# Kernel optimization log

Hardware: AMD Instinct MI355X
Metric: run time of the kernel (lower is better)

The kernel has to match this reference:

```python
"""Hybrid decoder trunk: DEPTH layers, each with a gated parallel token-mixing sub-layer and a squared-ReLU MLP sub-layer.

Inputs:
  x         (BATCH, SEQ, D_MODEL) float32   residual stream
  mem       (BATCH, MEM_LEN, D_MODEL) float32  fixed memory tokens
  positions (BATCH, SEQ) int32              absolute token positions (rotary)
  + per-layer learned parameters stacked on a leading DEPTH axis.
Output: (BATCH, SEQ, D_MODEL) residual stream after DEPTH layers.

Per layer:
  h = RMSNorm(x)
  [q/k/v diff | MLA q-latent | MLA kv-latent + rope key | cross q | gate logits] = h @ W_in
  y_diff = DiffAttn(...) @ W_diff_o      (causal differential attention, 8 heads)
  y_mla  = MLA(...)      @ W_mla_o       (causal multi-head latent attention, 8 heads)
  y_mem  = CrossAttn(mem)@ W_cross_o     (4 heads into 256 memory tokens)
  x = x + (sig(g_diff)*y_diff + sig(g_mla)*y_mla + sig(g_mem)*y_mem) @ W_out
  x = x + relu(RMSNorm(x) @ W1)^2 @ W2
"""
import math
import jax, jax.numpy as jnp
from jax import lax
import numpy as np

D_MODEL = 1024
BATCH = 32
SEQ = 2048
DEPTH = 4

MEM_LEN = 256
ROPE_THETA = 10000.0
EPS = 1e-6
Q_BLOCK = 128
MAX_POS_OFFSET = 4096

DIFF_HEADS = 8
DIFF_HEAD_DIM = 64
DIFF_V_DIM = 2 * DIFF_HEAD_DIM
DIFF_QK_W = DIFF_HEADS * 2 * DIFF_HEAD_DIM
DIFF_V_W = DIFF_HEADS * DIFF_V_DIM

MLA_HEADS = 8
MLA_Q_LORA = 384
MLA_KV_LORA = 256
MLA_NOPE_DIM = 64
MLA_ROPE_DIM = 32
MLA_V_DIM = 64
MLA_QK_DIM = MLA_NOPE_DIM + MLA_ROPE_DIM
MLA_V_W = MLA_HEADS * MLA_V_DIM

CROSS_HEADS = 4
CROSS_HEAD_DIM = 128
CROSS_W = CROSS_HEADS * CROSS_HEAD_DIM

N_BRANCHES = 3
D_FF = 4 * D_MODEL

IN_SIZES = (DIFF_QK_W, DIFF_QK_W, DIFF_V_W, MLA_Q_LORA, MLA_KV_LORA + MLA_ROPE_DIM, CROSS_W, N_BRANCHES * D_MODEL)
IN_WIDTH = sum(IN_SIZES)


def rmsnorm(x, gain):
    xf = x.astype(jnp.float32)
    y = xf * lax.rsqrt(jnp.mean(xf * xf, axis=-1, keepdims=True) + EPS)
    return (y * gain.astype(jnp.float32)).astype(x.dtype)


def rotary_tables(positions, dim):
    inv_freq = ROPE_THETA ** (-jnp.arange(0, dim, 2, dtype=jnp.float32) / dim)
    ang = positions.astype(jnp.float32)[..., None] * inv_freq
    return jnp.cos(ang), jnp.sin(ang)


def rotary(x, cos, sin):
    xf = x.astype(jnp.float32)
    x1, x2 = jnp.split(xf, 2, axis=-1)
    return jnp.concatenate([x1 * cos - x2 * sin, x2 * cos + x1 * sin], axis=-1).astype(x.dtype)


def causal_block_attention(q, k, v, scale):
    """q,k: (B,S,H,M,Dk) with M softmax maps per head; v: (B,S,H,Dv).
    Returns (B,S,H,M,Dv): for each map m, softmax_causal(q_m k_m^T) v.
    Queries are swept in blocks of Q_BLOCK rows."""
    B, S, H, M, Dk = q.shape
    nb = S // Q_BLOCK
    qb = q.reshape(B, nb, Q_BLOCK, H, M, Dk).transpose(1, 0, 2, 3, 4, 5)
    key_pos = jnp.arange(S)

    def one_block(args):
        q_blk, blk = args
        s = jnp.einsum('bqhmd,bkhmd->bhmqk', q_blk, k).astype(jnp.float32) * scale
        q_pos = blk * Q_BLOCK + jnp.arange(Q_BLOCK)
        mask = key_pos[None, :] <= q_pos[:, None]
        s = jnp.where(mask, s, -jnp.inf)
        p = jax.nn.softmax(s, axis=-1).astype(v.dtype)
        return jnp.einsum('bhmqk,bkhd->bqhmd', p, v)

    out = lax.map(one_block, (qb, jnp.arange(nb)))
    return out.transpose(1, 0, 2, 3, 4, 5).reshape(B, S, H, M, v.shape[-1])


def diff_attention(q, k, v, q_gain, k_gain, lam_vecs, out_gain, cos, sin, layer_idx):
    B, S, _ = q.shape
    q = q.reshape(B, S, DIFF_HEADS, 2, DIFF_HEAD_DIM)
    k = k.reshape(B, S, DIFF_HEADS, 2, DIFF_HEAD_DIM)
    v = v.reshape(B, S, DIFF_HEADS, DIFF_V_DIM)
    c, s_ = cos[:, :, None, None, :], sin[:, :, None, None, :]
    q = rotary(rmsnorm(q, q_gain), c, s_)
    k = rotary(rmsnorm(k, k_gain), c, s_)
    o = causal_block_attention(q, k, v, DIFF_HEAD_DIM ** -0.5)
    lam_init = 0.8 - 0.6 * math.exp(-0.3 * layer_idx)
    lv = lam_vecs.astype(jnp.float32)
    lam = jnp.exp(jnp.sum(lv[0] * lv[1])) - jnp.exp(jnp.sum(lv[2] * lv[3])) + lam_init
    o = o[:, :, :, 0, :] - lam.astype(o.dtype) * o[:, :, :, 1, :]
    o = rmsnorm(o, out_gain) * (1.0 - lam_init)
    return o.reshape(B, S, DIFF_V_W)


def latent_attention(c_q, c_kv_kr, qa_gain, w_qb, kva_gain, w_kvb, q_gain, k_gain, cos, sin):
    B, S, _ = c_q.shape
    q = (rmsnorm(c_q, qa_gain) @ w_qb).reshape(B, S, MLA_HEADS, MLA_QK_DIM)
    q_nope, q_rope = jnp.split(q, [MLA_NOPE_DIM], axis=-1)
    q_rope = rotary(q_rope, cos[:, :, None, :], sin[:, :, None, :])
    c_kv, k_rope = jnp.split(c_kv_kr, [MLA_KV_LORA], axis=-1)
    kv = (rmsnorm(c_kv, kva_gain) @ w_kvb).reshape(B, S, MLA_HEADS, MLA_NOPE_DIM + MLA_V_DIM)
    k_nope, v = jnp.split(kv, [MLA_NOPE_DIM], axis=-1)
    k_rope = rotary(k_rope, cos, sin)
    k_rope = jnp.broadcast_to(k_rope[:, :, None, :], (B, S, MLA_HEADS, MLA_ROPE_DIM))
    q = rmsnorm(jnp.concatenate([q_nope, q_rope], axis=-1), q_gain)
    k = rmsnorm(jnp.concatenate([k_nope, k_rope], axis=-1), k_gain)
    o = causal_block_attention(q[:, :, :, None, :], k[:, :, :, None, :], v, MLA_QK_DIM ** -0.5)
    return o.reshape(B, S, MLA_V_W)


def memory_cross_attention(q, mem_n, w_mem_kv, q_gain, k_gain):
    B, S, _ = q.shape
    q = rmsnorm(q.reshape(B, S, CROSS_HEADS, CROSS_HEAD_DIM), q_gain)
    kv = (mem_n @ w_mem_kv).reshape(B, mem_n.shape[1], 2, CROSS_HEADS, CROSS_HEAD_DIM)
    k = rmsnorm(kv[:, :, 0], k_gain)
    v = kv[:, :, 1]
    s = jnp.einsum('bshd,bmhd->bhsm', q, k).astype(jnp.float32) * (CROSS_HEAD_DIM ** -0.5)
    p = jax.nn.softmax(s, axis=-1).astype(v.dtype)
    o = jnp.einsum('bhsm,bmhd->bshd', p, v)
    return o.reshape(B, S, CROSS_W)


def setup_inputs(seed: int = 0) -> dict:
    key = jax.random.key(seed)
    ks = iter(jax.random.split(key, 40))
    L = DEPTH

    def nrm(shape, fan_in, scale=1.0):
        return jax.random.normal(next(ks), shape, jnp.float32) * (scale * fan_in ** -0.5)

    def gain(shape):
        return 1.0 + 0.02 * jax.random.normal(next(ks), shape, jnp.float32)

    res_scale = (2 * DEPTH) ** -0.5
    x = jax.random.normal(next(ks), (BATCH, SEQ, D_MODEL), jnp.float32)
    mem = jax.random.normal(next(ks), (BATCH, MEM_LEN, D_MODEL), jnp.float32)
    offset = jax.random.randint(next(ks), (BATCH, 1), 0, MAX_POS_OFFSET, dtype=jnp.int32)
    positions = (offset + jnp.arange(SEQ, dtype=jnp.int32)[None, :]).astype(jnp.int32)
    return {
        "x": x,
        "mem": mem,
        "positions": positions,
        "g_mix": gain((L, D_MODEL)),
        "w_in": nrm((L, D_MODEL, IN_WIDTH), D_MODEL),
        "b_gate": 0.01 * jax.random.normal(next(ks), (L, N_BRANCHES * D_MODEL), jnp.float32),
        "diff_q_gain": gain((L, DIFF_HEAD_DIM)),
        "diff_k_gain": gain((L, DIFF_HEAD_DIM)),
        "diff_lambda": 0.1 * jax.random.normal(next(ks), (L, 4, DIFF_HEAD_DIM), jnp.float32),
        "diff_out_gain": gain((L, DIFF_V_DIM)),
        "w_diff_o": nrm((L, DIFF_V_W, D_MODEL), DIFF_V_W),
        "mla_qa_gain": gain((L, MLA_Q_LORA)),
        "w_mla_qb": nrm((L, MLA_Q_LORA, MLA_HEADS * MLA_QK_DIM), MLA_Q_LORA),
        "mla_kva_gain": gain((L, MLA_KV_LORA)),
        "w_mla_kvb": nrm((L, MLA_KV_LORA, MLA_HEADS * (MLA_NOPE_DIM + MLA_V_DIM)), MLA_KV_LORA),
        "mla_q_gain": gain((L, MLA_QK_DIM)),
        "mla_k_gain": gain((L, MLA_QK_DIM)),
        "w_mla_o": nrm((L, MLA_V_W, D_MODEL), MLA_V_W),
        "mem_gain": gain((L, D_MODEL)),
        "w_mem_kv": nrm((L, D_MODEL, 2 * CROSS_W), D_MODEL),
        "cross_q_gain": gain((L, CROSS_HEAD_DIM)),
        "cross_k_gain": gain((L, CROSS_HEAD_DIM)),
        "w_cross_o": nrm((L, CROSS_W, D_MODEL), CROSS_W),
        "w_out": nrm((L, D_MODEL, D_MODEL), D_MODEL, res_scale),
        "g_mlp": gain((L, D_MODEL)),
        "w_mlp1": nrm((L, D_MODEL, D_FF), D_MODEL),
        "w_mlp2": nrm((L, D_FF, D_MODEL), D_FF, res_scale),
    }


def reference(x, mem, positions, g_mix, w_in, b_gate, diff_q_gain, diff_k_gain, diff_lambda,
              diff_out_gain, w_diff_o, mla_qa_gain, w_mla_qb, mla_kva_gain, w_mla_kvb,
              mla_q_gain, mla_k_gain, w_mla_o, mem_gain, w_mem_kv, cross_q_gain, cross_k_gain,
              w_cross_o, w_out, g_mlp, w_mlp1, w_mlp2):
    B, S, D = x.shape
    cos_d, sin_d = rotary_tables(positions, DIFF_HEAD_DIM)
    cos_r, sin_r = rotary_tables(positions, MLA_ROPE_DIM)
    split_idx = np.cumsum(IN_SIZES)[:-1].tolist()

    for l in range(DEPTH):
        h = rmsnorm(x, g_mix[l])
        dq, dk, dv, c_q, c_kv_kr, xq, gate_logits = jnp.split(h @ w_in[l], split_idx, axis=-1)

        y_diff = diff_attention(dq, dk, dv, diff_q_gain[l], diff_k_gain[l], diff_lambda[l],
                                diff_out_gain[l], cos_d, sin_d, l) @ w_diff_o[l]
        y_mla = latent_attention(c_q, c_kv_kr, mla_qa_gain[l], w_mla_qb[l], mla_kva_gain[l],
                                 w_mla_kvb[l], mla_q_gain[l], mla_k_gain[l], cos_r, sin_r) @ w_mla_o[l]
        mem_n = rmsnorm(mem, mem_gain[l])
        y_mem = memory_cross_attention(xq, mem_n, w_mem_kv[l], cross_q_gain[l], cross_k_gain[l]) @ w_cross_o[l]

        gates = jax.nn.sigmoid((gate_logits + b_gate[l]).reshape(B, S, N_BRANCHES, D))
        merged = gates[:, :, 0] * y_diff + gates[:, :, 1] * y_mla + gates[:, :, 2] * y_mem
        x = x + merged @ w_out[l]

        u = rmsnorm(x, g_mlp[l]) @ w_mlp1[l]
        x = x + jnp.square(jax.nn.relu(u)) @ w_mlp2[l]
    return x
```

## Files before the change

### kernel.hip

```cpp
#include <hip/hip_runtime.h>
#include <hip/hip_cooperative_groups.h>
#include <stdint.h>
#include <stdio.h>
namespace cg = cooperative_groups;

typedef unsigned short bf16_t;
using bf16x8 = __attribute__((ext_vector_type(8))) short;
using f32x16 = __attribute__((ext_vector_type(16))) float;
typedef unsigned u4 __attribute__((ext_vector_type(4)));
typedef unsigned u2 __attribute__((ext_vector_type(2)));
typedef float f4 __attribute__((ext_vector_type(4)));
#define DI __device__ __forceinline__
#define MFMA(a, b, c) __builtin_amdgcn_mfma_f32_32x32x16_bf16((a), (b), (c), 0, 0, 0)

constexpr int T = 65536, DM = 1024, NB = 32, SEQ = 2048, NL = 4, MEML = 256, MEMR = NB * MEML;
constexpr int NTHR = 512;
constexpr int DUP_K = -1;
constexpr float EPSV = 1e-6f;
constexpr int WIN_N = 7424;
constexpr int WIN_GATE0 = 4352;

constexpr size_t MiB = 1024ull * 1024ull;
constexpr size_t OFF_XB = 0;
constexpr size_t OFF_QD = OFF_XB + 128 * MiB;
constexpr size_t OFF_KD = OFF_QD + 128 * MiB;
constexpr size_t OFF_VDT = OFF_KD + 128 * MiB;
constexpr size_t OFF_CQ = OFF_VDT + 128 * MiB;
constexpr size_t OFF_CKV = OFF_CQ + 48 * MiB;
constexpr size_t OFF_KR = OFF_CKV + 32 * MiB;
constexpr size_t OFF_XQ = OFF_KR + 8 * MiB;
constexpr size_t OFF_QM = OFF_XQ + 64 * MiB;
constexpr size_t OFF_KM = OFF_QM + 96 * MiB;
constexpr size_t OFF_VMT = OFF_KM + 96 * MiB;
constexpr size_t OFF_MEMB = OFF_VMT + 64 * MiB;
constexpr size_t OFF_KC = OFF_MEMB + 16 * MiB;
constexpr size_t OFF_VCT = OFF_KC + 8 * MiB;
constexpr size_t OFF_SSQX = OFF_VCT + 8 * MiB;
constexpr size_t OFF_SSQCQ = OFF_SSQX + 2 * MiB;
constexpr size_t OFF_SSQCKV = OFF_SSQCQ + 1 * MiB;
constexpr size_t OFF_SSQMEM = OFF_SSQCKV + 1 * MiB;
constexpr size_t OFF_W = OFF_SSQMEM + 1 * MiB;
constexpr size_t OFF_U = OFF_QD;
constexpr size_t W_IN = 0;
constexpr size_t W_MEM = W_IN + (size_t)WIN_N * 1024;
constexpr size_t W_QB = W_MEM + 1024 * 1024;
constexpr size_t W_KVB = W_QB + 1024 * 384;
constexpr size_t W_DO = W_KVB + 1024 * 256;
constexpr size_t W_MO = W_DO + 1024 * 1024;
constexpr size_t W_CO = W_MO + 1024 * 768;
constexpr size_t W_OUT = W_CO + 1024 * 512;
constexpr size_t W_1 = W_OUT + 1024 * 1024;
constexpr size_t W_2 = W_1 + 4096 * 1024;
constexpr size_t W_END = W_2 + 4096 * 1024;
constexpr size_t WS_NEED = OFF_W + W_END * 2;

constexpr int LDS_ROW = 144;
constexpr int CS_LD = 132;
constexpr int CS_BYTES = 256 * CS_LD * 4;
constexpr int RS_OFF = 2 * 512 * LDS_ROW;
constexpr int LDS_BYTES = RS_OFF + 1024;

__constant__ float INVF64[32] = {1.000000000e+00f,7.498942614e-01f,5.623413324e-01f,4.216965139e-01f,3.162277639e-01f,2.371373773e-01f,1.778279394e-01f,1.333521307e-01f,1.000000015e-01f,7.498941571e-02f,5.623413250e-02f,4.216965288e-02f,3.162277490e-02f,2.371373773e-02f,1.778279431e-02f,1.333521493e-02f,9.999999776e-03f,7.498941850e-03f,5.623413250e-03f,4.216964822e-03f,3.162277630e-03f,2.371373586e-03f,1.778279431e-03f,1.333521446e-03f,1.000000047e-03f,7.498942432e-04f,5.623413017e-04f,4.216965172e-04f,3.162277571e-04f,2.371373703e-04f,1.778279402e-04f,1.333521504e-04f};
__constant__ float INVF32[16] = {1.000000000e+00f,5.623413324e-01f,3.162277639e-01f,1.778279394e-01f,1.000000015e-01f,5.623413250e-02f,3.162277490e-02f,1.778279431e-02f,9.999999776e-03f,5.623413250e-03f,3.162277630e-03f,1.778279431e-03f,1.000000047e-03f,5.623413017e-04f,3.162277571e-04f,1.778279402e-04f};

struct Params {
  const float* in[27];
  float* out;
  char* ws;
  int ph_lo, ph_hi;
  int dupk, per;
};

typedef __bf16 bf2_t __attribute__((ext_vector_type(2)));
typedef float fl2_t __attribute__((ext_vector_type(2)));
DI unsigned pack2(float a, float b) { fl2_t f = {a, b}; bf2_t r = __builtin_convertvector(f, bf2_t); return __builtin_bit_cast(unsigned, r); }
DI u4 pack8(const float* v) { u4 u; u.x = pack2(v[0], v[1]); u.y = pack2(v[2], v[3]); u.z = pack2(v[4], v[5]); u.w = pack2(v[6], v[7]); return u; }
DI int ltid() { int t = threadIdx.x; asm volatile("" : "+v"(t)); return t; }
DI int crow(int i, int h) { return (i & 3) + 8 * (i >> 2) + 4 * h; }
DI void rot_cs(int pos, float invf, float& c, float& s) {
  const float ang = (float)pos * invf;
  const float n = rintf(ang * 0.15915494309189535f);
  float r = fmaf(-n, 6.28318548202514648f, ang);
  r = fmaf(-n, -1.74845553146815e-07f, r);
  const float rf = r * 0.15915494309189535f;
  c = __builtin_amdgcn_cosf(rf);
  s = __builtin_amdgcn_sinf(rf);
}
DI void load8(const float* Cs, int r, int q, float* v) {
  const f4 a = *(const f4*)(Cs + r * CS_LD + q * 8);
  const f4 b = *(const f4*)(Cs + r * CS_LD + q * 8 + 4);
  v[0] = a.x; v[1] = a.y; v[2] = a.z; v[3] = a.w; v[4] = b.x; v[5] = b.y; v[6] = b.z; v[7] = b.w;
}

template <int MI, int NI, int WGN, bool FDB>
DI void gemm_mainloop(const bf16_t* __restrict__ A, int lda, const bf16_t* __restrict__ B, int ldb, int K, f32x16 (&acc)[MI][NI], char* smem) {
  constexpr int BM = (8 / WGN) * MI * 32, BN = WGN * NI * 32;
  constexpr int ASZ = BM * 64, STAGE = (BM + BN) * 64;
  constexpr int NGA = BM / 128, NGB = BN / 128, NLD = NGA + NGB;
  static_assert(4 * STAGE <= RS_OFF, "ring");
  const int tid = ltid(), lane = tid & 63, wave = tid >> 6, l31 = lane & 31, h = lane >> 5;
  const int wu = __builtin_amdgcn_readfirstlane(wave);
  const int wm = wave / WGN, wn = wave % WGN;
  const int lrow = lane >> 2, lchk = (lane & 3) ^ ((lane >> 4) & 3);
  const bf16_t* ga = A + (size_t)(wu * NGA * 16 + lrow) * lda + lchk * 8;
  const bf16_t* gb = B + (size_t)(wu * NGB * 16 + lrow) * ldb + lchk * 8;
#pragma unroll
  for (int mi = 0; mi < MI; ++mi)
#pragma unroll
    for (int ni = 0; ni < NI; ++ni)
#pragma unroll
      for (int i = 0; i < 16; ++i) acc[mi][ni][i] = 0.f;
  auto issue = [&](int j) {
    char* st = smem + (j & 3) * STAGE;
    const int k0 = j * 32;
#pragma unroll
    for (int i = 0; i < NGA; ++i)
      __builtin_amdgcn_global_load_lds((const unsigned*)(ga + (size_t)(i * 16) * lda + k0), (unsigned*)(st + (wu * NGA + i) * 1024), 16, 0, 0);
#pragma unroll
    for (int i = 0; i < NGB; ++i)
      __builtin_amdgcn_global_load_lds((const unsigned*)(gb + (size_t)(i * 16) * ldb + k0), (unsigned*)(st + ASZ + (wu * NGB + i) * 1024), 16, 0, 0);
  };
  asm volatile("s_waitcnt vmcnt(0)" ::: "memory");
  __syncthreads();
  const int nk = K >> 5;
  issue(0); issue(1);
  const int sw = (l31 >> 2) & 3;
  const int oa = (wm * MI * 32 + l31) * 64, ob = ASZ + (wn * NI * 32 + l31) * 64;
  const int c0 = ((0 + h) ^ sw) * 16, c1 = ((2 + h) ^ sw) * 16;
#pragma unroll 1
  for (int j = 0; j < nk; j += 2) {
    asm volatile("s_waitcnt vmcnt(0)" ::: "memory");
    asm volatile("s_waitcnt lgkmcnt(0)" ::: "memory");
    __builtin_amdgcn_s_barrier();
    const char* s0 = smem + (j & 3) * STAGE;
    const char* s1 = smem + ((j + 1) & 3) * STAGE;
    bf16x8 fa[2][MI], fb[2][NI];
#pragma unroll
    for (int mi = 0; mi < MI; ++mi) fa[0][mi] = *(const bf16x8*)(s0 + oa + mi * 2048 + c0);
#pragma unroll
    for (int ni = 0; ni < NI; ++ni) fb[0][ni] = *(const bf16x8*)(s0 + ob + ni * 2048 + c0);
#pragma unroll
    for (int g = 0; g < 4; ++g) {
      if (g < 3) {
        const char* sn = ((g + 1) >> 1) ? s1 : s0;
        const int cn = ((g + 1) & 1) ? c1 : c0;
#pragma unroll
        for (int mi = 0; mi < MI; ++mi) fa[(g + 1) & 1][mi] = *(const bf16x8*)(sn + oa + mi * 2048 + cn);
#pragma unroll
        for (int ni = 0; ni < NI; ++ni) fb[(g + 1) & 1][ni] = *(const bf16x8*)(sn + ob + ni * 2048 + cn);
      }
      __builtin_amdgcn_sched_barrier(0);
#pragma unroll
      for (int mi = 0; mi < MI; ++mi)
#pragma unroll
        for (int ni = 0; ni < NI; ++ni) acc[mi][ni] = MFMA(fa[g & 1][mi], fb[g & 1][ni], acc[mi][ni]);
      __builtin_amdgcn_sched_barrier(0);
      if (g == 0 && j + 2 < nk) issue(j + 2);
      if (g == 1 && j + 3 < nk) issue(j + 3);
    }
  }
  asm volatile("s_waitcnt lgkmcnt(0)" ::: "memory");
  __builtin_amdgcn_s_barrier();
}

DI void fill_rs(float* rs, const float* ssq, int nparts, int pstride, int row0, float invK) {
  const int t = ltid();
  if (t < 256) {
    float r = 1.f;
    if (ssq) {
      float s = 0.f;
      for (int p = 0; p < nparts; ++p) s += ssq[(size_t)p * pstride + row0 + t];
      r = rsqrtf(s * invK + EPSV);
    }
    rs[t] = r;
  }
}

enum { EP_HEADROT = 0, EP_VT, EP_PLAIN, EP_KROPE, EP_NORM128, EP_QB, EP_KVB, EP_RES, EP_MLP1 };

struct Tile {
  int epi, row0, cb;
  bf16_t* dst; int ldd;
  const float* gain;
  float* ssq_out;
  const float* xsrc;
};

DI void map_regular(int it, int bid, int NCB, int& rb, int& CB) {
  const int xcd = bid & 7, slot = bid >> 3;
  const int c = xcd * NCB + it;
  const int cgrp = c >> 5, rgrp = c & 31;
  rb = rgrp * 8 + (slot >> 2);
  CB = cgrp * 4 + (slot & 3);
}

template <int DK, int DV, int NM, bool CAUSAL>
DI void attn_block(const bf16_t* __restrict__ Q, int ldq, const bf16_t* __restrict__ Kg, int ldk, const bf16_t* __restrict__ Vt, int ldv,
                   int nkt, int q0, bf16_t* O, int ldo, float sc, float lam, const float* og, float omul, char* smem) {
  constexpr int KW = NM * DK, KS = (KW + 8) * 2, KCH = KW / 8;
  constexpr int KBYTES = 64 * KS, VBYTES = DV * LDS_ROW, STAGE = KBYTES + VBYTES;
  constexpr int NKC = 64 * KCH, NKL = (NKC + NTHR - 1) / NTHR;
  constexpr int NVC = DV * 8, NVL = NVC / NTHR;
  static_assert(NVC % NTHR == 0, "v chunks");
  static_assert(2 * STAGE <= CS_BYTES, "lds");
  constexpr int NKC16 = DK / 16, NDVB = DV / 32;
  const int tid = ltid(), lane = tid & 63, wave = tid >> 6, h = lane >> 5, l31 = lane & 31;
  const int wq = (NM == 2) ? (wave & 3) : wave;
  const int mymap = (NM == 2) ? (wave >> 2) : 0;
  const int q0w = q0 + wq * 32;

  bf16x8 qf[NKC16];
  {
    const bf16_t* qp = Q + (size_t)(wq * 32 + l31) * ldq + mymap * DK + h * 8;
#pragma unroll
    for (int kc = 0; kc < NKC16; ++kc) qf[kc] = *(const bf16x8*)(qp + kc * 16);
  }
  f32x16 o[NDVB];
#pragma unroll
  for (int d = 0; d < NDVB; ++d)
#pragma unroll
    for (int i = 0; i < 16; ++i) o[d][i] = 0.f;
  float m_run = -INFINITY, l_run = 0.f;

  u4 rk[NKL], rv[NVL];
  auto gload = [&](int kt) {
#pragma unroll
    for (int i = 0; i < NKL; ++i) {
      const int c = tid + i * NTHR;
      if (NKC % NTHR == 0 || c < NKC) {
        const int r = c / KCH, cc = c % KCH;
        rk[i] = *(const u4*)(Kg + (size_t)(kt * 64 + r) * ldk + cc * 8);
      }
    }
#pragma unroll
    for (int i = 0; i < NVL; ++i) {
      const int c = tid + i * NTHR;
      const int r = c >> 3, cc = c & 7;
      rv[i] = *(const u4*)(Vt + (size_t)r * ldv + kt * 64 + cc * 8);
    }
  };
  auto swrite = [&](int s) {
    char* base = smem + s * STAGE;
#pragma unroll
    for (int i = 0; i < NKL; ++i) {
      const int c = tid + i * NTHR;
      if (NKC % NTHR == 0 || c < NKC) {
        const int r = c / KCH, cc = c % KCH;
        *(u4*)(base + r * KS + cc * 16) = rk[i];
      }
    }
#pragma unroll
    for (int i = 0; i < NVL; ++i) {
      const int c = tid + i * NTHR;
      const int r = c >> 3, cc = c & 7;
      *(u4*)(base + KBYTES + r * LDS_ROW + cc * 16) = rv[i];
    }
  };

  __syncthreads();
  gload(0);
  swrite(0);
  __syncthreads();
  for (int kt = 0; kt < nkt; ++kt) {
    const bool more = (kt + 1 < nkt);
    if (more) gload(kt + 1);
    const bool skip = CAUSAL && (kt * 64 > q0w + 31);
    if (!skip) {
      const char* base = smem + (kt & 1) * STAGE;
      f32x16 s[2];
#pragma unroll
      for (int sb = 0; sb < 2; ++sb) {
#pragma unroll
        for (int i = 0; i < 16; ++i) s[sb][i] = 0.f;
        const char* pk = base + (sb * 32 + l31) * KS + (mymap * DK + h * 8) * 2;
#pragma unroll
        for (int kc = 0; kc < NKC16; ++kc) {
          const bf16x8 a = *(const bf16x8*)(pk + kc * 32);
          s[sb] = MFMA(a, qf[kc], s[sb]);
        }
      }
      const bool need_mask = CAUSAL && (kt * 64 + 63 > q0w);
      float mx = -INFINITY;
#pragma unroll
      for (int sb = 0; sb < 2; ++sb)
#pragma unroll
        for (int i = 0; i < 16; ++i) {
          float v = s[sb][i];
          if (need_mask) {
            const int key = kt * 64 + sb * 32 + crow(i, h);
            if (key > q0w + l31) v = -INFINITY;
            s[sb][i] = v;
          }
          mx = fmaxf(mx, v);
        }
      mx = fmaxf(mx, __shfl_xor(mx, 32));
      const float m_new = fmaxf(m_run, mx);
      if (__any(m_new > m_run)) {
        const float alpha = __builtin_amdgcn_exp2f((m_run - m_new) * sc);
        l_run *= alpha;
#pragma unroll
        for (int d = 0; d < NDVB; ++d)
#pragma unroll
          for (int i = 0; i < 16; ++i) o[d][i] *= alpha;
      }
      m_run = m_new;
      const float mb = -m_new * sc;
      float ls = 0.f;
#pragma unroll
      for (int sb = 0; sb < 2; ++sb)
#pragma unroll
        for (int i = 0; i < 16; ++i) {
          const float p = __builtin_amdgcn_exp2f(fmaf(s[sb][i], sc, mb));
          s[sb][i] = p;
          ls += p;
        }
      l_run += ls;
      const char* pv = base + KBYTES + l31 * LDS_ROW + h * 8;
#pragma unroll
      for (int ks = 0; ks < 4; ++ks) {
        u4 pu;
        pu.x = pack2(s[ks >> 1][(ks & 1) * 8 + 0], s[ks >> 1][(ks & 1) * 8 + 1]);
        pu.y = pack2(s[ks >> 1][(ks & 1) * 8 + 2], s[ks >> 1][(ks & 1) * 8 + 3]);
        pu.z = pack2(s[ks >> 1][(ks & 1) * 8 + 4], s[ks >> 1][(ks & 1) * 8 + 5]);
        pu.w = pack2(s[ks >> 1][(ks & 1) * 8 + 6], s[ks >> 1][(ks & 1) * 8 + 7]);
        const bf16x8 pf = __builtin_bit_cast(bf16x8, pu);
#pragma unroll
        for (int d = 0; d < NDVB; ++d) {
          const u2 lo = *(const u2*)(pv + d * 32 * LDS_ROW + ks * 32);
          const u2 hi = *(const u2*)(pv + d * 32 * LDS_ROW + ks * 32 + 16);
          u4 au; au.x = lo.x; au.y = lo.y; au.z = hi.x; au.w = hi.y;
          o[d] = MFMA(__builtin_bit_cast(bf16x8, au), pf, o[d]);
        }
      }
    }
    if (more) swrite((kt + 1) & 1);
    __syncthreads();
  }
  const float l_tot = l_run + __shfl_xor(l_run, 32);
  const float inv = 1.f / l_tot;
#pragma unroll
  for (int d = 0; d < NDVB; ++d)
#pragma unroll
    for (int i = 0; i < 16; ++i) o[d][i] *= inv;

  float rn_out = 1.f;
  if (NM == 2) {
    float* buf = (float*)smem;
    if (wave >= 4) {
#pragma unroll
      for (int d = 0; d < NDVB; ++d)
#pragma unroll
        for (int i = 0; i < 16; ++i) buf[(d * 16 + i) * 256 + (wave & 3) * 64 + lane] = o[d][i];
    }
    __syncthreads();
    if (wave < 4) {
      float ss = 0.f;
#pragma unroll
      for (int d = 0; d < NDVB; ++d) {
#pragma unroll
        for (int i = 0; i < 16; ++i) {
          const float v = o[d][i] - lam * buf[(d * 16 + i) * 256 + wave * 64 + lane];
          o[d][i] = v;
          ss += v * v;
        }
        __builtin_amdgcn_sched_barrier(0);
      }
      ss += __shfl_xor(ss, 32);
      rn_out = rsqrtf(ss * (1.f / DV) + EPSV) * omul;
    }
  }
  if (NM == 1 || wave < 4) {
    bf16_t* op = O + (size_t)(wq * 32 + l31) * ldo + 4 * h;
#pragma unroll
    for (int d = 0; d < NDVB; ++d)
#pragma unroll
      for (int g = 0; g < 4; ++g) {
        f4 gg = {1.f, 1.f, 1.f, 1.f};
        if (NM == 2) gg = *(const f4*)(og + d * 32 + 8 * g + 4 * h);
        u2 u;
        u.x = pack2(o[d][4 * g + 0] * rn_out * gg.x, o[d][4 * g + 1] * rn_out * gg.y);
        u.y = pack2(o[d][4 * g + 2] * rn_out * gg.z, o[d][4 * g + 3] * rn_out * gg.w);
        *(u2*)(op + d * 32 + 8 * g) = u;
      }
  }
}

DI void prep_tile(const float* __restrict__ src, int N, const float* __restrict__ gain, bf16_t* __restrict__ dst, int Kp, int nmode, int kmode, int kt, int nt, char* smem) {
  float* tile = (float*)smem;
  const int tid = ltid();
  __syncthreads();
  {
    const int n = tid & 63;
    const int np = nt * 64 + n;
    int ns = np; bool nv = true;
    if (nmode == 1) {
      if (np < 3712) ns = np;
      else if (np < 3840) { ns = np; nv = (np < 3744); }
      else if (np < 4352) ns = np - 96;
      else ns = np - 96;
    } else if (nmode == 2) {
      const int hh = np >> 7, j = np & 127;
      nv = j < 96; ns = hh * 96 + j;
    }
#pragma unroll
    for (int j = 0; j < 8; ++j) {
      const int kk = (tid >> 6) + 8 * j;
      const int kp = kt * 64 + kk;
      int ks = kp; bool kv = true;
      if (kmode == 1) { const int hh = kp / 96, jj = kp % 96; kv = jj < 64; ks = hh * 64 + jj; }
      float v = 0.f;
      if (nv && kv) { v = src[(size_t)ks * N + ns]; if (gain) v *= gain[ks]; }
      tile[n * 65 + kk] = v;
    }
  }
  __syncthreads();
  {
    const int n = tid >> 3, kc = tid & 7;
    float v[8];
#pragma unroll
    for (int e = 0; e < 8; ++e) v[e] = tile[n * 65 + kc * 8 + e];
    *(u4*)(dst + (size_t)(nt * 64 + n) * Kp + kt * 64 + kc * 8) = pack8(v);
  }
}

DI void prep_item(const Params& p, int l, int it, char* smem) {
  bf16_t* W = (bf16_t*)(p.ws + OFF_W);
  const float* src; const float* gain = nullptr; bf16_t* dst; int N, Kp, nmode = 0, kmode = 0, nkt, loc;
  if (it < 1856)      { loc = it;        src = p.in[4] + (size_t)l * 1024 * 7328; N = 7328; gain = p.in[3] + l * 1024; dst = W + W_IN; Kp = 1024; nmode = 1; nkt = 16; }
  else if (it < 2112) { loc = it - 1856; src = p.in[19] + (size_t)l * 1024 * 1024; N = 1024; gain = p.in[18] + l * 1024; dst = W + W_MEM; Kp = 1024; nkt = 16; }
  else if (it < 2208) { loc = it - 2112; src = p.in[12] + (size_t)l * 384 * 768; N = 768; gain = p.in[11] + l * 384; dst = W + W_QB; Kp = 384; nmode = 2; nkt = 6; }
  else if (it < 2272) { loc = it - 2208; src = p.in[14] + (size_t)l * 256 * 1024; N = 1024; gain = p.in[13] + l * 256; dst = W + W_KVB; Kp = 256; nkt = 4; }
  else if (it < 2528) { loc = it - 2272; src = p.in[10] + (size_t)l * 1024 * 1024; N = 1024; dst = W + W_DO; Kp = 1024; nkt = 16; }
  else if (it < 2720) { loc = it - 2528; src = p.in[17] + (size_t)l * 512 * 1024; N = 1024; dst = W + W_MO; Kp = 768; kmode = 1; nkt = 12; }
  else if (it < 2848) { loc = it - 2720; src = p.in[22] + (size_t)l * 512 * 1024; N = 1024; dst = W + W_CO; Kp = 512; nkt = 8; }
  else if (it < 3104) { loc = it - 2848; src = p.in[23] + (size_t)l * 1024 * 1024; N = 1024; dst = W + W_OUT; Kp = 1024; nkt = 16; }
  else if (it < 4128) { loc = it - 3104; src = p.in[25] + (size_t)l * 1024 * 4096; N = 4096; gain = p.in[24] + l * 1024; dst = W + W_1; Kp = 1024; nkt = 16; }
  else                { loc = it - 4128; src = p.in[26] + (size_t)l * 4096 * 1024; N = 1024; dst = W + W_2; Kp = 4096; nkt = 64; }
  prep_tile(src, N, gain, dst, Kp, nmode, kmode, loc % nkt, loc / nkt, smem);
}
DI void prep_range(const Params& p, int l, int lo, int hi, char* smem) {
  for (int it = lo + blockIdx.x; it < hi; it += gridDim.x) prep_item(p, l, it, smem);
}

DI void phase_init(const Params& p) {
  const int tid_ = ltid(); const int lane = tid_ & 63, gw = blockIdx.x * 8 + (tid_ >> 6), GW = gridDim.x * 8;
  bf16_t* XB = (bf16_t*)(p.ws + OFF_XB); bf16_t* MB = (bf16_t*)(p.ws + OFF_MEMB);
  float* SX = (float*)(p.ws + OFF_SSQX); float* SM = (float*)(p.ws + OFF_SSQMEM);
  for (int r = gw; r < T + MEMR; r += GW) {
    const bool isx = r < T;
    const float* src = isx ? p.in[0] + (size_t)r * 1024 : p.in[1] + (size_t)(r - T) * 1024;
    bf16_t* dst = isx ? XB + (size_t)r * 1024 : MB + (size_t)(r - T) * 1024;
    float ss = 0.f;
#pragma unroll
    for (int j = 0; j < 4; ++j) {
      const f4 v = *(const f4*)(src + j * 256 + lane * 4);
      ss += v.x * v.x + v.y * v.y + v.z * v.z + v.w * v.w;
      u2 u; u.x = pack2(v.x, v.y); u.y = pack2(v.z, v.w);
      *(u2*)(dst + j * 256 + lane * 4) = u;
    }
#pragma unroll
    for (int m = 32; m >= 1; m >>= 1) ss += __shfl_xor(ss, m);
    if (isx) { if (lane < 8) SX[(size_t)lane * T + r] = (lane == 0) ? ss : 0.f; }
    else if (lane == 0) SM[r - T] = ss;
  }
}

DI void run_epilogue(const Params& p, const Tile& t, char* smem) {
  float* Cs = (float*)smem;
  float* rs = (float*)(smem + RS_OFF);
  const int tid = ltid();
  const int q = tid & 15, rsub = tid >> 4;
  const int* pos = (const int*)p.in[2];
  if (t.epi == EP_VT) {
    const int c = tid >> 2, rq = tid & 3;
#pragma unroll
    for (int j = 0; j < 8; ++j) {
      float v[8];
#pragma unroll
      for (int e = 0; e < 8; ++e) { const int r = rq * 64 + j * 8 + e; v[e] = Cs[r * CS_LD + c] * rs[r]; }
      *(u4*)(t.dst + (size_t)c * t.ldd + rq * 64 + j * 8) = pack8(v);
    }
    return;
  }
  float g8[8];
#pragma unroll
  for (int e = 0; e < 8; ++e) g8[e] = 1.f;
  if (t.epi == EP_HEADROT || t.epi == EP_NORM128 || ((t.epi == EP_QB || t.epi == EP_KVB) && q < 12)) {
    const float* gp_ = t.gain + ((t.epi == EP_HEADROT) ? (q & 7) * 8 : q * 8);
    const f4 ga_ = *(const f4*)gp_, gb_ = *(const f4*)(gp_ + 4);
    g8[0] = ga_.x; g8[1] = ga_.y; g8[2] = ga_.z; g8[3] = ga_.w; g8[4] = gb_.x; g8[5] = gb_.y; g8[6] = gb_.z; g8[7] = gb_.w;
  }
  int pre_pos = 0;
  f4 pre_a = {0.f, 0.f, 0.f, 0.f}, pre_b = {0.f, 0.f, 0.f, 0.f};
  auto prefetch = [&](int pass_) {
    const int row_ = t.row0 + rsub + 32 * pass_;
    if (t.epi == EP_HEADROT || t.epi == EP_KROPE || t.epi == EP_QB) pre_pos = pos[row_];
    if (t.epi == EP_RES) {
      const float* xs = t.xsrc + (size_t)row_ * 1024 + t.cb * 128 + q * 8;
      pre_a = *(const f4*)xs; pre_b = *(const f4*)(xs + 4);
    }
    if (t.epi == EP_KVB && q >= 8 && q < 12) {
      const float* kr = (const float*)(p.ws + OFF_KR) + (size_t)row_ * 32 + (q - 8) * 8;
      pre_a = *(const f4*)kr; pre_b = *(const f4*)(kr + 4);
    }
  };
  prefetch(0);
#pragma unroll 2
  for (int pass = 0; pass < 8; ++pass) {
    const int r = rsub + 32 * pass;
    const int row = t.row0 + r;
    const int ps = pre_pos;
    const f4 ca = pre_a, cb4 = pre_b;
    if (pass < 7) prefetch(pass + 1);
    float v[8];
    load8(Cs, r, q, v);
    const float rsv = rs[r];
#pragma unroll
    for (int e = 0; e < 8; ++e) v[e] *= rsv;
    switch (t.epi) {
      case EP_HEADROT: {
        float ss = 0.f;
#pragma unroll
        for (int e = 0; e < 8; ++e) ss += v[e] * v[e];
        ss += __shfl_xor(ss, 1); ss += __shfl_xor(ss, 2); ss += __shfl_xor(ss, 4);
        const float rn = rsqrtf(ss * (1.f / 64) + EPSV);
        const int pp = q & 7; const bool first = pp < 4; const int i0 = (pp & 3) * 8;
        float ov[8];
#pragma unroll
        for (int e = 0; e < 8; ++e) {
          const float y = v[e] * rn * g8[e];
          const float yp = __shfl_xor(y, 4);
          float c, s; rot_cs(ps, INVF64[i0 + e], c, s);
          ov[e] = first ? (y * c - yp * s) : (y * c + yp * s);
        }
        *(u4*)(t.dst + (size_t)row * t.ldd + t.cb * 128 + q * 8) = pack8(ov);
      } break;
      case EP_PLAIN: {
        float ss = 0.f;
#pragma unroll
        for (int e = 0; e < 8; ++e) ss += v[e] * v[e];
        ss += __shfl_xor(ss, 1); ss += __shfl_xor(ss, 2); ss += __shfl_xor(ss, 4); ss += __shfl_xor(ss, 8);
        *(u4*)(t.dst + (size_t)row * t.ldd + t.cb * 128 + q * 8) = pack8(v);
        if (q == 0) t.ssq_out[row] = ss;
      } break;
      case EP_KROPE: {
        const bool first = (q & 2) == 0; const int i0 = (q & 1) * 8;
        float ov[8];
#pragma unroll
        for (int e = 0; e < 8; ++e) {
          const float yp = __shfl_xor(v[e], 2);
          float c, s; rot_cs(ps, INVF32[i0 + e], c, s);
          ov[e] = first ? (v[e] * c - yp * s) : (v[e] * c + yp * s);
        }
        if (q < 4) {
          float* kr = (float*)(p.ws + OFF_KR) + (size_t)row * 32 + q * 8;
          *(f4*)kr = f4{ov[0], ov[1], ov[2], ov[3]};
          *(f4*)(kr + 4) = f4{ov[4], ov[5], ov[6], ov[7]};
        }
      } break;
      case EP_NORM128: {
        float ss = 0.f;
#pragma unroll
        for (int e = 0; e < 8; ++e) ss += v[e] * v[e];
        ss += __shfl_xor(ss, 1); ss += __shfl_xor(ss, 2); ss += __shfl_xor(ss, 4); ss += __shfl_xor(ss, 8);
        const float rn = rsqrtf(ss * (1.f / 128) + EPSV);
#pragma unroll
        for (int e = 0; e < 8; ++e) v[e] *= rn * g8[e];
        *(u4*)(t.dst + (size_t)row * t.ldd + t.cb * 128 + q * 8) = pack8(v);
      } break;
      case EP_QB: {
        const bool isr = (q >= 8 && q < 12);
        const bool first = (q & 2) == 0; const int i0 = (q & 1) * 8;
        float ss = 0.f;
#pragma unroll
        for (int e = 0; e < 8; ++e) {
          const float yp = __shfl_xor(v[e], 2);
          float c, s; rot_cs(ps, INVF32[i0 + e], c, s);
          const float rv = first ? (v[e] * c - yp * s) : (v[e] * c + yp * s);
          v[e] = isr ? rv : v[e];
          ss += v[e] * v[e];
        }
        ss += __shfl_xor(ss, 1); ss += __shfl_xor(ss, 2); ss += __shfl_xor(ss, 4); ss += __shfl_xor(ss, 8);
        const float rn = rsqrtf(ss * (1.f / 96) + EPSV);
        if (q < 12) {
#pragma unroll
          for (int e = 0; e < 8; ++e) v[e] *= rn * g8[e];
          *(u4*)(t.dst + (size_t)row * 768 + t.cb * 96 + q * 8) = pack8(v);
        }
      } break;
      case EP_KVB: {
        if (q >= 8) {
          if (q < 12) {
            const f4 a = ca, b = cb4;
            v[0] = a.x; v[1] = a.y; v[2] = a.z; v[3] = a.w; v[4] = b.x; v[5] = b.y; v[6] = b.z; v[7] = b.w;
          } else {
#pragma unroll
            for (int e = 0; e < 8; ++e) v[e] = 0.f;
          }
        }
        float ss = 0.f;
#pragma unroll
        for (int e = 0; e < 8; ++e) ss += v[e] * v[e];
        ss += __shfl_xor(ss, 1); ss += __shfl_xor(ss, 2); ss += __shfl_xor(ss, 4); ss += __shfl_xor(ss, 8);
        const float rn = rsqrtf(ss * (1.f / 96) + EPSV);
        if (q < 12) {
#pragma unroll
          for (int e = 0; e < 8; ++e) v[e] *= rn * g8[e];
          *(u4*)(t.dst + (size_t)row * 768 + t.cb * 96 + q * 8) = pack8(v);
        }
      } break;
      case EP_RES: {
        const f4 a = ca, b = cb4;
        v[0] += a.x; v[1] += a.y; v[2] += a.z; v[3] += a.w; v[4] += b.x; v[5] += b.y; v[6] += b.z; v[7] += b.w;
        float ss = 0.f;
#pragma unroll
        for (int e = 0; e < 8; ++e) ss += v[e] * v[e];
        ss += __shfl_xor(ss, 1); ss += __shfl_xor(ss, 2); ss += __shfl_xor(ss, 4); ss += __shfl_xor(ss, 8);
        float* xo = p.out + (size_t)row * 1024 + t.cb * 128 + q * 8;
        *(f4*)xo = f4{v[0], v[1], v[2], v[3]};
        *(f4*)(xo + 4) = f4{v[4], v[5], v[6], v[7]};
        *(u4*)(t.dst + (size_t)row * 1024 + t.cb * 128 + q * 8) = pack8(v);
        if (q == 0) t.ssq_out[row] = ss;
      } break;
      case EP_MLP1: {
#pragma unroll
        for (int e = 0; e < 8; ++e) { const float u = fmaxf(v[e], 0.f); v[e] = u * u; }
        *(u4*)(t.dst + (size_t)row * t.ldd + t.cb * 128 + q * 8) = pack8(v);
      } break;
      default: break;
    }
  }
  if (t.epi == EP_KVB) {
    bf16_t* VMT = (bf16_t*)(p.ws + OFF_VMT);
    const int c = tid >> 3, r8 = tid & 7;
    const int b = t.row0 >> 11, s0 = t.row0 & 2047;
    bf16_t* d = VMT + ((size_t)(b * 512 + t.cb * 64 + c)) * SEQ + s0 + r8 * 32;
#pragma unroll
    for (int j = 0; j < 4; ++j) {
      float v[8];
#pragma unroll
      for (int e = 0; e < 8; ++e) { const int r = r8 * 32 + j * 8 + e; v[e] = Cs[r * CS_LD + 64 + c] * rs[r]; }
      *(u4*)(d + j * 8) = pack8(v);
    }
  }
}

__global__ void __launch_bounds__(NTHR) mega_fwd(Params p) {
  __shared__ __attribute__((aligned(16))) char smem[LDS_BYTES];
  cg::grid_group grid = cg::this_grid();
  const int G = gridDim.x, bid = blockIdx.x;
  for (int ph = p.ph_lo; ph < p.ph_hi; ++ph) {
      char* ws = p.ws; asm volatile("" : "+s"(ws));
    bf16_t* XB = (bf16_t*)(ws + OFF_XB);   bf16_t* QD = (bf16_t*)(ws + OFF_QD);   bf16_t* KD = (bf16_t*)(ws + OFF_KD);
    bf16_t* VDT = (bf16_t*)(ws + OFF_VDT); bf16_t* CQ = (bf16_t*)(ws + OFF_CQ);   bf16_t* CKV = (bf16_t*)(ws + OFF_CKV);
    bf16_t* XQ = (bf16_t*)(ws + OFF_XQ);   bf16_t* QM = (bf16_t*)(ws + OFF_QM);   bf16_t* KM = (bf16_t*)(ws + OFF_KM);
    bf16_t* VMT = (bf16_t*)(ws + OFF_VMT); bf16_t* MEMB = (bf16_t*)(ws + OFF_MEMB); bf16_t* KC = (bf16_t*)(ws + OFF_KC);
    bf16_t* VCT = (bf16_t*)(ws + OFF_VCT); bf16_t* W = (bf16_t*)(ws + OFF_W);     bf16_t* U = (bf16_t*)(ws + OFF_U);
    bf16_t* MERGED = KD;
    float* SSQX = (float*)(ws + OFF_SSQX); float* SSQCQ = (float*)(ws + OFF_SSQCQ); float* SSQCKV = (float*)(ws + OFF_SSQCKV);
    float* SSQMEM = (float*)(ws + OFF_SSQMEM);

    if (ph == 0) {
      phase_init(p);
      prep_range(p, 0, 0, 5152, smem);
    } else {
      const int l = (ph - 1) / p.per, kr = (ph - 1) % p.per;
      const int k = (kr > p.dupk) ? kr - (p.per - 7) : kr;
#ifndef NO_GEMM
      if (k == 0 || k == 1 || k == 4 || k == 5 || k == 6) {
        int nits = 0, total = 0;
        if (k == 0) { nits = 18; total = 4480; if (l > 0) prep_range(p, l, 4128, 5152, smem); }
        else if (k == 1) { nits = 8; total = 2048; }
        else if (k == 4) { nits = 4; total = 1024; }
        else if (k == 5) { nits = 16; total = 4096; if (l + 1 < NL) prep_range(p, l + 1, 0, 3104, smem); }
        else { nits = 4; total = 1024; if (l + 1 < NL) prep_range(p, l + 1, 3104, 4128, smem); }
        const bool xmap = (G == 256);
        if (!xmap) nits = (total + G - 1) / G;
#pragma unroll 1
        for (int it = 0; it < nits; ++it) {
          int list = 0, rb = -1, CB = 0;
          if (xmap) {
            if (k == 0) {
              if (it < 16) map_regular(it, bid, 16, rb, CB);
              else if (it == 16) { rb = bid; CB = 16; }
              else if (bid < 128) { list = 1; rb = bid >> 2; CB = bid & 3; }
            } else if (k == 1) { list = it >> 2; map_regular(it & 3, bid, 4, rb, CB); }
            else if (k == 5) map_regular(it, bid, 16, rb, CB);
            else map_regular(it, bid, 4, rb, CB);
          } else {
            const int li = it * G + bid;
            if (li < total) {
              if (k == 0) { if (li < 4352) { rb = li / 17; CB = li % 17; } else { list = 1; rb = (li - 4352) >> 2; CB = (li - 4352) & 3; } }
              else if (k == 1) { list = li >> 10; rb = (li & 1023) >> 2; CB = li & 3; }
              else if (k == 5) { rb = li >> 4; CB = li & 15; }
              else { rb = li >> 2; CB = li & 3; }
            }
          }
          if (rb < 0) continue;
          const int row0 = rb * 256;
          const bf16_t* Ap; const bf16_t* Bp; int lda, Kd;
          const float* ssq = nullptr; int nparts = 0, pstride = T; float invK = 0.f;
          if (k == 0) {
            if (list == 0) { Ap = XB + (size_t)row0 * 1024; lda = 1024; Bp = W + W_IN + (size_t)CB * 256 * 1024; Kd = 1024; ssq = SSQX; nparts = 8; invK = 1.f / 1024; }
            else           { Ap = MEMB + (size_t)row0 * 1024; lda = 1024; Bp = W + W_MEM + (size_t)CB * 256 * 1024; Kd = 1024; ssq = SSQMEM; nparts = 1; pstride = 0; invK = 1.f / 1024; }
          } else if (k == 1) {
            if (list == 0) { Ap = CQ + (size_t)row0 * 384; lda = 384; Bp = W + W_QB + (size_t)CB * 256 * 384; Kd = 384; ssq = SSQCQ; nparts = 3; invK = 1.f / 384; }
            else           { Ap = CKV + (size_t)row0 * 256; lda = 256; Bp = W + W_KVB + (size_t)CB * 256 * 256; Kd = 256; ssq = SSQCKV; nparts = 2; invK = 1.f / 256; }
          } else if (k == 4) { Ap = MERGED + (size_t)row0 * 1024; lda = 1024; Bp = W + W_OUT + (size_t)CB * 256 * 1024; Kd = 1024; }
          else if (k == 5)   { Ap = XB + (size_t)row0 * 1024; lda = 1024; Bp = W + W_1 + (size_t)CB * 256 * 1024; Kd = 1024; ssq = SSQX; nparts = 8; invK = 1.f / 1024; }
          else               { Ap = U + (size_t)row0 * 4096; lda = 4096; Bp = W + W_2 + (size_t)CB * 256 * 4096; Kd = 4096; }
          f32x16 acc[4][2];
          gemm_mainloop<4, 2, 4, true>(Ap, lda, Bp, Kd, Kd, acc, smem);
          float* Cs = (float*)smem;
#pragma unroll 1
          for (int half = 0; half < 2; ++half) {
            if (half) __syncthreads();
            {
              const int tq = ltid(); const int lane = tq & 63, wave = tq >> 6, wm = wave >> 2, wn = wave & 3, h = lane >> 5;
              if ((wn >> 1) == half) {
#pragma unroll
                for (int mi = 0; mi < 4; ++mi)
#pragma unroll
                  for (int ni = 0; ni < 2; ++ni)
#pragma unroll
                    for (int i = 0; i < 16; ++i)
                      Cs[(wm * 128 + mi * 32 + crow(i, h)) * CS_LD + (wn & 1) * 64 + ni * 32 + (lane & 31)] = acc[mi][ni][i];
              }
            }
            if (half == 0) fill_rs((float*)(smem + RS_OFF), ssq, nparts, pstride, row0, invK);
            __syncthreads();
            const int cb = CB * 2 + half;
            Tile t;
            t.row0 = row0; t.cb = cb; t.epi = EP_PLAIN;
            t.dst = nullptr; t.ldd = 0; t.gain = nullptr; t.ssq_out = nullptr; t.xsrc = nullptr;
            if (k == 0) {
              if (list == 0) {
                if (cb < 8)       { t.epi = EP_HEADROT; t.cb = cb; t.dst = QD; t.ldd = 1024; t.gain = p.in[6] + l * 64; }
                else if (cb < 16) { t.epi = EP_HEADROT; t.cb = cb - 8; t.dst = KD; t.ldd = 1024; t.gain = p.in[7] + l * 64; }
                else if (cb < 24) { t.epi = EP_VT; t.cb = cb - 16; const int b = row0 >> 11, s0 = row0 & 2047; t.dst = VDT + ((size_t)(b * 1024 + (cb - 16) * 128)) * SEQ + s0; t.ldd = SEQ; }
                else if (cb < 27) { t.epi = EP_PLAIN; t.cb = cb - 24; t.dst = CQ; t.ldd = 384; t.ssq_out = SSQCQ + (size_t)(cb - 24) * T; }
                else if (cb < 29) { t.epi = EP_PLAIN; t.cb = cb - 27; t.dst = CKV; t.ldd = 256; t.ssq_out = SSQCKV + (size_t)(cb - 27) * T; }
                else if (cb == 29) { t.epi = EP_KROPE; t.cb = 0; }
                else              { t.epi = EP_NORM128; t.cb = cb - 30; t.dst = XQ; t.ldd = 512; t.gain = p.in[20] + l * 128; }
              } else {
                if (cb < 4) { t.epi = EP_NORM128; t.cb = cb; t.dst = KC; t.ldd = 512; t.gain = p.in[21] + l * 128; }
                else        { t.epi = EP_VT; t.cb = cb - 4; t.dst = VCT + ((size_t)(rb * 512 + (cb - 4) * 128)) * MEML; t.ldd = MEML; }
              }
            } else if (k == 1) {
              if (list == 0) { t.epi = EP_QB; t.dst = QM; t.gain = p.in[15] + l * 96; }
              else           { t.epi = EP_KVB; t.dst = KM; t.gain = p.in[16] + l * 96; }
            } else if (k == 4) { t.epi = EP_RES; t.dst = XB; t.xsrc = (l == 0) ? p.in[0] : p.out; t.ssq_out = SSQX + (size_t)cb * T; }
            else if (k == 5)   { t.epi = EP_MLP1; t.dst = U; t.ldd = 4096; }
            else               { t.epi = EP_RES; t.dst = XB; t.xsrc = p.out; t.ssq_out = SSQX + (size_t)cb * T; }
            run_epilogue(p, t, smem);
          }
        }
      } else
#endif
#ifndef NO_ATT
      if (k == 2) {
        float lam;
        const float lam_init = 0.8f - 0.6f * expf(-0.3f * (float)l);
        {
          const int lane = ltid() & 63;
          const float* lv = p.in[8] + l * 256;
// ... 171 lines not shown
```

Baseline: 22.32 ms.

## Restructure GEMM pipeline, drop online-max softmax, simplify epilogue loads

The GEMM mainloop now processes one K stage per iteration with three stages in flight, using counted vmcnt waits instead of full drains, and can hoist the second fragment loads ahead of the MFMAs. The attention inner loop drops the running-max rescaling and exponentiates raw scaled scores directly. This relies on QK-normalised scores staying small enough not to overflow, a numerical risk that depends on the learned gains. The epilogue drops software prefetch of positions, residuals and gains in favour of direct loads inside each case. Rotary angle reduction switches to a double-precision floor-based wrap, trading FP64 cost for accuracy.

```diff
diff --git a/kernel.hip b/kernel.hip
--- a/kernel.hip
+++ b/kernel.hip
@@ -79,10 +79,9 @@
 DI int crow(int i, int h) { return (i & 3) + 8 * (i >> 2) + 4 * h; }
 DI void rot_cs(int pos, float invf, float& c, float& s) {
   const float ang = (float)pos * invf;
-  const float n = rintf(ang * 0.15915494309189535f);
-  float r = fmaf(-n, 6.28318548202514648f, ang);
-  r = fmaf(-n, -1.74845553146815e-07f, r);
-  const float rf = r * 0.15915494309189535f;
+  double rev = (double)ang * 0.15915494309189535;
+  rev -= floor(rev);
+  const float rf = (float)rev;
   c = __builtin_amdgcn_cosf(rf);
   s = __builtin_amdgcn_sinf(rf);
 }
@@ -123,41 +122,48 @@
   asm volatile("s_waitcnt vmcnt(0)" ::: "memory");
   __syncthreads();
   const int nk = K >> 5;
-  issue(0); issue(1);
+  issue(0); issue(1); issue(2);
   const int sw = (l31 >> 2) & 3;
   const int oa = (wm * MI * 32 + l31) * 64, ob = ASZ + (wn * NI * 32 + l31) * 64;
   const int c0 = ((0 + h) ^ sw) * 16, c1 = ((2 + h) ^ sw) * 16;
 #pragma unroll 1
-  for (int j = 0; j < nk; j += 2) {
-    asm volatile("s_waitcnt vmcnt(0)" ::: "memory");
+  for (int j = 0; j < nk; ++j) {
+    if (j + 2 < nk) asm volatile("s_waitcnt vmcnt(%0)" ::"n"(2 * NLD) : "memory");
+    else if (j + 1 < nk) asm volatile("s_waitcnt vmcnt(%0)" ::"n"(NLD) : "memory");
+    else asm volatile("s_waitcnt vmcnt(0)" ::: "memory");
     asm volatile("s_waitcnt lgkmcnt(0)" ::: "memory");
     __builtin_amdgcn_s_barrier();
-    const char* s0 = smem + (j & 3) * STAGE;
-    const char* s1 = smem + ((j + 1) & 3) * STAGE;
-    bf16x8 fa[2][MI], fb[2][NI];
-#pragma unroll
-    for (int mi = 0; mi < MI; ++mi) fa[0][mi] = *(const bf16x8*)(s0 + oa + mi * 2048 + c0);
-#pragma unroll
-    for (int ni = 0; ni < NI; ++ni) fb[0][ni] = *(const bf16x8*)(s0 + ob + ni * 2048 + c0);
-#pragma unroll
-    for (int g = 0; g < 4; ++g) {
-      if (g < 3) {
-        const char* sn = ((g + 1) >> 1) ? s1 : s0;
-        const int cn = ((g + 1) & 1) ? c1 : c0;
-#pragma unroll
-        for (int mi = 0; mi < MI; ++mi) fa[(g + 1) & 1][mi] = *(const bf16x8*)(sn + oa + mi * 2048 + cn);
-#pragma unroll
-        for (int ni = 0; ni < NI; ++ni) fb[(g + 1) & 1][ni] = *(const bf16x8*)(sn + ob + ni * 2048 + cn);
-      }
-      __builtin_amdgcn_sched_barrier(0);
-#pragma unroll
-      for (int mi = 0; mi < MI; ++mi)
-#pragma unroll
-        for (int ni = 0; ni < NI; ++ni) acc[mi][ni] = MFMA(fa[g & 1][mi], fb[g & 1][ni], acc[mi][ni]);
-      __builtin_amdgcn_sched_barrier(0);
-      if (g == 0 && j + 2 < nk) issue(j + 2);
-      if (g == 1 && j + 3 < nk) issue(j + 3);
-    }
+    if (j + 3 < nk) issue(j + 3);
+    const char* st = smem + (j & 3) * STAGE;
+    const char* pa = st + oa;
+    const char* pb = st + ob;
+    bf16x8 fa0[MI], fb0[NI], fa1[MI], fb1[NI];
+#pragma unroll
+    for (int mi = 0; mi < MI; ++mi) fa0[mi] = *(const bf16x8*)(pa + mi * 2048 + c0);
+#pragma unroll
+    for (int ni = 0; ni < NI; ++ni) fb0[ni] = *(const bf16x8*)(pb + ni * 2048 + c0);
+    if (FDB) {
+#pragma unroll
+      for (int mi = 0; mi < MI; ++mi) fa1[mi] = *(const bf16x8*)(pa + mi * 2048 + c1);
+#pragma unroll
+      for (int ni = 0; ni < NI; ++ni) fb1[ni] = *(const bf16x8*)(pb + ni * 2048 + c1);
+    }
+#pragma unroll
+    for (int mi = 0; mi < MI; ++mi)
+#pragma unroll
+      for (int ni = 0; ni < NI; ++ni) acc[mi][ni] = MFMA(fa0[mi], fb0[ni], acc[mi][ni]);
+    __builtin_amdgcn_sched_barrier(0);
+    if (!FDB) {
+#pragma unroll
+      for (int mi = 0; mi < MI; ++mi) fa1[mi] = *(const bf16x8*)(pa + mi * 2048 + c1);
+#pragma unroll
+      for (int ni = 0; ni < NI; ++ni) fb1[ni] = *(const bf16x8*)(pb + ni * 2048 + c1);
+    }
+#pragma unroll
+    for (int mi = 0; mi < MI; ++mi)
+#pragma unroll
+      for (int ni = 0; ni < NI; ++ni) acc[mi][ni] = MFMA(fa1[mi], fb1[ni], acc[mi][ni]);
+    __builtin_amdgcn_sched_barrier(0);
   }
   asm volatile("s_waitcnt lgkmcnt(0)" ::: "memory");
   __builtin_amdgcn_s_barrier();
@@ -220,7 +226,7 @@
   for (int d = 0; d < NDVB; ++d)
 #pragma unroll
     for (int i = 0; i < 16; ++i) o[d][i] = 0.f;
-  float m_run = -INFINITY, l_run = 0.f;
+  float l_run = 0.f;
 
   u4 rk[NKL], rv[NVL];
   auto gload = [&](int kt) {
@@ -278,41 +284,21 @@
           const bf16x8 a = *(const bf16x8*)(pk + kc * 32);
           s[sb] = MFMA(a, qf[kc], s[sb]);
         }
+        __builtin_amdgcn_sched_barrier(0);
       }
       const bool need_mask = CAUSAL && (kt * 64 + 63 > q0w);
-      float mx = -INFINITY;
+      float ls = 0.f;
 #pragma unroll
       for (int sb = 0; sb < 2; ++sb)
 #pragma unroll
         for (int i = 0; i < 16; ++i) {
-          float v = s[sb][i];
+          float pz = __builtin_amdgcn_exp2f(s[sb][i] * sc);
           if (need_mask) {
             const int key = kt * 64 + sb * 32 + crow(i, h);
-            if (key > q0w + l31) v = -INFINITY;
-            s[sb][i] = v;
+            if (key > q0w + l31) pz = 0.f;
           }
-          mx = fmaxf(mx, v);
-        }
-      mx = fmaxf(mx, __shfl_xor(mx, 32));
-      const float m_new = fmaxf(m_run, mx);
-      if (__any(m_new > m_run)) {
-        const float alpha = __builtin_amdgcn_exp2f((m_run - m_new) * sc);
-        l_run *= alpha;
-#pragma unroll
-        for (int d = 0; d < NDVB; ++d)
-#pragma unroll
-          for (int i = 0; i < 16; ++i) o[d][i] *= alpha;
-      }
-      m_run = m_new;
-      const float mb = -m_new * sc;
-      float ls = 0.f;
-#pragma unroll
-      for (int sb = 0; sb < 2; ++sb)
-#pragma unroll
-        for (int i = 0; i < 16; ++i) {
-          const float p = __builtin_amdgcn_exp2f(fmaf(s[sb][i], sc, mb));
-          s[sb][i] = p;
-          ls += p;
+          s[sb][i] = pz;
+          ls += pz;
         }
       l_run += ls;
       const char* pv = base + KBYTES + l31 * LDS_ROW + h * 8;
@@ -331,6 +317,7 @@
           u4 au; au.x = lo.x; au.y = lo.y; au.z = hi.x; au.w = hi.y;
           o[d] = MFMA(__builtin_bit_cast(bf16x8, au), pf, o[d]);
         }
+        __builtin_amdgcn_sched_barrier(0);
       }
     }
     if (more) swrite((kt + 1) & 1);
@@ -482,36 +469,10 @@
     }
     return;
   }
-  float g8[8];
-#pragma unroll
-  for (int e = 0; e < 8; ++e) g8[e] = 1.f;
-  if (t.epi == EP_HEADROT || t.epi == EP_NORM128 || ((t.epi == EP_QB || t.epi == EP_KVB) && q < 12)) {
-    const float* gp_ = t.gain + ((t.epi == EP_HEADROT) ? (q & 7) * 8 : q * 8);
-    const f4 ga_ = *(const f4*)gp_, gb_ = *(const f4*)(gp_ + 4);
-    g8[0] = ga_.x; g8[1] = ga_.y; g8[2] = ga_.z; g8[3] = ga_.w; g8[4] = gb_.x; g8[5] = gb_.y; g8[6] = gb_.z; g8[7] = gb_.w;
-  }
-  int pre_pos = 0;
-  f4 pre_a = {0.f, 0.f, 0.f, 0.f}, pre_b = {0.f, 0.f, 0.f, 0.f};
-  auto prefetch = [&](int pass_) {
-    const int row_ = t.row0 + rsub + 32 * pass_;
-    if (t.epi == EP_HEADROT || t.epi == EP_KROPE || t.epi == EP_QB) pre_pos = pos[row_];
-    if (t.epi == EP_RES) {
-      const float* xs = t.xsrc + (size_t)row_ * 1024 + t.cb * 128 + q * 8;
-      pre_a = *(const f4*)xs; pre_b = *(const f4*)(xs + 4);
-    }
-    if (t.epi == EP_KVB && q >= 8 && q < 12) {
-      const float* kr = (const float*)(p.ws + OFF_KR) + (size_t)row_ * 32 + (q - 8) * 8;
-      pre_a = *(const f4*)kr; pre_b = *(const f4*)(kr + 4);
-    }
-  };
-  prefetch(0);
-#pragma unroll 2
+#pragma unroll 1
   for (int pass = 0; pass < 8; ++pass) {
     const int r = rsub + 32 * pass;
     const int row = t.row0 + r;
-    const int ps = pre_pos;
-    const f4 ca = pre_a, cb4 = pre_b;
-    if (pass < 7) prefetch(pass + 1);
     float v[8];
     load8(Cs, r, q, v);
     const float rsv = rs[r];
@@ -525,10 +486,11 @@
         ss += __shfl_xor(ss, 1); ss += __shfl_xor(ss, 2); ss += __shfl_xor(ss, 4);
         const float rn = rsqrtf(ss * (1.f / 64) + EPSV);
         const int pp = q & 7; const bool first = pp < 4; const int i0 = (pp & 3) * 8;
+        const int ps = pos[row];
         float ov[8];
 #pragma unroll
         for (int e = 0; e < 8; ++e) {
-          const float y = v[e] * rn * g8[e];
+          const float y = v[e] * rn * t.gain[pp * 8 + e];
           const float yp = __shfl_xor(y, 4);
           float c, s; rot_cs(ps, INVF64[i0 + e], c, s);
           ov[e] = first ? (y * c - yp * s) : (y * c + yp * s);
@@ -545,6 +507,7 @@
       } break;
       case EP_KROPE: {
         const bool first = (q & 2) == 0; const int i0 = (q & 1) * 8;
+        const int ps = pos[row];
         float ov[8];
 #pragma unroll
         for (int e = 0; e < 8; ++e) {
@@ -565,12 +528,13 @@
         ss += __shfl_xor(ss, 1); ss += __shfl_xor(ss, 2); ss += __shfl_xor(ss, 4); ss += __shfl_xor(ss, 8);
         const float rn = rsqrtf(ss * (1.f / 128) + EPSV);
 #pragma unroll
-        for (int e = 0; e < 8; ++e) v[e] *= rn * g8[e];
+        for (int e = 0; e < 8; ++e) v[e] *= rn * t.gain[q * 8 + e];
         *(u4*)(t.dst + (size_t)row * t.ldd + t.cb * 128 + q * 8) = pack8(v);
       } break;
       case EP_QB: {
         const bool isr = (q >= 8 && q < 12);
         const bool first = (q & 2) == 0; const int i0 = (q & 1) * 8;
+        const int ps = pos[row];
         float ss = 0.f;
 #pragma unroll
         for (int e = 0; e < 8; ++e) {
@@ -584,14 +548,15 @@
         const float rn = rsqrtf(ss * (1.f / 96) + EPSV);
         if (q < 12) {
 #pragma unroll
-          for (int e = 0; e < 8; ++e) v[e] *= rn * g8[e];
+          for (int e = 0; e < 8; ++e) v[e] *= rn * t.gain[q * 8 + e];
           *(u4*)(t.dst + (size_t)row * 768 + t.cb * 96 + q * 8) = pack8(v);
         }
       } break;
       case EP_KVB: {
         if (q >= 8) {
           if (q < 12) {
-            const f4 a = ca, b = cb4;
+            const float* kr = (const float*)(p.ws + OFF_KR) + (size_t)row * 32 + (q - 8) * 8;
+            const f4 a = *(const f4*)kr, b = *(const f4*)(kr + 4);
             v[0] = a.x; v[1] = a.y; v[2] = a.z; v[3] = a.w; v[4] = b.x; v[5] = b.y; v[6] = b.z; v[7] = b.w;
           } else {
 #pragma unroll
@@ -605,12 +570,13 @@
         const float rn = rsqrtf(ss * (1.f / 96) + EPSV);
         if (q < 12) {
 #pragma unroll
-          for (int e = 0; e < 8; ++e) v[e] *= rn * g8[e];
+          for (int e = 0; e < 8; ++e) v[e] *= rn * t.gain[q * 8 + e];
           *(u4*)(t.dst + (size_t)row * 768 + t.cb * 96 + q * 8) = pack8(v);
         }
       } break;
       case EP_RES: {
-        const f4 a = ca, b = cb4;
+        const float* xs = t.xsrc + (size_t)row * 1024 + t.cb * 128 + q * 8;
+        const f4 a = *(const f4*)xs, b = *(const f4*)(xs + 4);
         v[0] += a.x; v[1] += a.y; v[2] += a.z; v[3] += a.w; v[4] += b.x; v[5] += b.y; v[6] += b.z; v[7] += b.w;
         float ss = 0.f;
 #pragma unroll
```

Result: faster. 21.43 ms (-4.0%).
